# Kernel tuning notes

Measured on AMD Instinct MI355X. Metric: run time of the kernel, lower is better.

## Reference

```python
"""Hybrid autoregressive decoder layer with Hymba-style parallel head groups.

Per layer (pre-RMSNorm everywhere, one shared residual stream):
  h = h + 1/2 * SwiGLU_1(RMSNorm(h))                      (macaron half-step FFN)
  n = RMSNorm(h); u = n @ W_in                            (single combined input projection)
      columns of u are partitioned into two head groups:
        differential attention: 4 heads, q/k = 2 x 64 per head, v = 128 per head
        RWKV-7 time mixing:     8 heads of 64 (r, k, v) + decay / in-context-rate / gate LoRA inputs
  h = h + concat(diff_attn, rwkv7) @ W_out                (single output projection)
  h = h + 1/2 * SwiGLU_2(RMSNorm(h))                      (macaron half-step FFN)
16 learned meta tokens are prepended before the first layer and dropped at the end.

Inputs: x (BATCH, SEQ, D_MODEL) float32; meta_tokens (16, D_MODEL); all other
parameters carry a leading DEPTH axis.  Output: (BATCH, SEQ, D_MODEL).
"""
import math
import jax
import jax.numpy as jnp
from jax import lax

D_MODEL = 1024
BATCH = 2
SEQ = 8192
DEPTH = 1

N_META = 16
Q_BLOCK = 128
ROPE_THETA = 500000.0
NORM_EPS = 1e-6
DA_HEADS = 4
DA_QK_DIM = 64
DA_V_DIM = 2 * DA_QK_DIM
DA_WIDTH = DA_HEADS * DA_V_DIM
DA_QK_WIDTH = DA_HEADS * 2 * DA_QK_DIM
ROPE_DIM = DA_QK_DIM // 4
RW_HEAD = 64
RW_WIDTH = D_MODEL - DA_WIDTH
RW_HEADS = RW_WIDTH // RW_HEAD
D_DECAY_LORA = 64
D_AAA_LORA = 64
D_GATE_LORA = 160
GN_EPS = 64e-5
MIX_WIDTH = DA_WIDTH + RW_WIDTH
DA_IN = 2 * DA_QK_WIDTH + DA_WIDTH
RW_IN = 3 * RW_WIDTH + D_DECAY_LORA + D_AAA_LORA + D_GATE_LORA
N_IN = DA_IN + RW_IN
D_FF = 2816


def rms_norm(x, g, eps=NORM_EPS):
    xf = x.astype(jnp.float32)
    y = xf * lax.rsqrt(jnp.mean(xf * xf, axis=-1, keepdims=True) + eps)
    return (y * g.astype(jnp.float32)).astype(x.dtype)


def swiglu(x, w_gate, w_up, w_down):
    return (jax.nn.silu(x @ w_gate) * (x @ w_up)) @ w_down


def rope_tables(length):
    pos = jnp.arange(length, dtype=jnp.float32)
    inv_freq = ROPE_THETA ** (-jnp.arange(0, ROPE_DIM, 2, dtype=jnp.float32) / ROPE_DIM)
    ang = pos[:, None] * inv_freq[None, :]
    return jnp.cos(ang), jnp.sin(ang)


def apply_partial_rope(x, cos, sin):
    half = ROPE_DIM // 2
    c = cos[None, :, None, None, :].astype(x.dtype)
    s = sin[None, :, None, None, :].astype(x.dtype)
    x1, x2, rest = x[..., :half], x[..., half:ROPE_DIM], x[..., ROPE_DIM:]
    return jnp.concatenate([x1 * c - x2 * s, x2 * c + x1 * s, rest], axis=-1)


def token_shift(u, mix):
    prev = jnp.pad(u, ((0, 0), (1, 0), (0, 0)))[:, :-1]
    return u + (prev - u) * mix


def diff_attention(q, k, v, q_norm, k_norm, lq1, lk1, lq2, lk2, subln, cos, sin, lam_init):
    B, L, _ = q.shape
    q = q.reshape(B, L, DA_HEADS, 2, DA_QK_DIM)
    k = k.reshape(B, L, DA_HEADS, 2, DA_QK_DIM)
    v = v.reshape(B, L, DA_HEADS, DA_V_DIM)
    q = apply_partial_rope(rms_norm(q, q_norm), cos, sin)
    k = apply_partial_rope(rms_norm(k, k_norm), cos, sin)
    f32 = jnp.float32
    lam = (jnp.exp(jnp.sum(lq1.astype(f32) * lk1.astype(f32)))
           - jnp.exp(jnp.sum(lq2.astype(f32) * lk2.astype(f32))) + lam_init)
    kh = jnp.transpose(k, (0, 2, 3, 1, 4))
    vh = jnp.transpose(v, (0, 2, 1, 3))
    nb = L // Q_BLOCK
    qb = jnp.transpose(q, (0, 2, 3, 1, 4)).reshape(B, DA_HEADS, 2, nb, Q_BLOCK, DA_QK_DIM)
    qb = jnp.transpose(qb, (3, 0, 1, 2, 4, 5))
    kpos = jnp.arange(L)
    scale = DA_QK_DIM ** -0.5

    def one_block(args):
        q_blk, bi = args
        s = jnp.einsum('bhcqd,bhckd->bhcqk', q_blk, kh, preferred_element_type=f32) * scale
        qpos = bi * Q_BLOCK + jnp.arange(Q_BLOCK)
        s = jnp.where(kpos[None, :] <= qpos[:, None], s, -jnp.inf)
        p = jax.nn.softmax(s, axis=-1)
        attn = p[:, :, 0] - lam * p[:, :, 1]
        return jnp.einsum('bhqk,bhkd->bhqd', attn.astype(vh.dtype), vh)

    o = lax.map(one_block, (qb, jnp.arange(nb)))
    o = jnp.transpose(o, (1, 0, 3, 2, 4)).reshape(B, L, DA_HEADS, DA_V_DIM)
    o = rms_norm(o, subln) * (1.0 - lam_init)
    return o.reshape(B, L, DA_WIDTH)


def rwkv7_time_mix(r, k, v, w_lo, a_lo, g_lo, w0, w2, a0, a2, g2, k_k, k_a, r_k, ln_w, ln_b):
    B, L, C = r.shape
    f32 = jnp.float32

    def heads(t):
        return t.astype(f32).reshape(B, L, RW_HEADS, RW_HEAD)

    w_log = -jax.nn.softplus(-(w0 + jnp.tanh(w_lo) @ w2).astype(f32)) - 0.5
    decay = jnp.exp(-jnp.exp(w_log))
    a = jax.nn.sigmoid((a0 + a_lo @ a2).astype(f32))
    g = jax.nn.sigmoid(g_lo) @ g2
    kk = heads(k * k_k)
    kk = kk / jnp.maximum(jnp.linalg.norm(kk, axis=-1, keepdims=True), 1e-12)
    k = k.astype(f32) * (1.0 + (a - 1.0) * k_a.astype(f32))
    rh, kh, vh, wh, ah = heads(r), heads(k), heads(v), heads(decay), heads(a)
    a_neg = -kk
    b_vec = kk * ah

    def step(S, inp):
        r_t, w_t, k_t, v_t, an_t, b_t = inp
        sa = jnp.einsum('bhvk,bhk->bhv', S, an_t)
        S = S * w_t[:, :, None, :] + sa[..., None] * b_t[:, :, None, :] + v_t[..., None] * k_t[:, :, None, :]
        return S, jnp.einsum('bhvk,bhk->bhv', S, r_t)

    def seq_major(t):
        return jnp.swapaxes(t, 0, 1)

    S0 = jnp.zeros((B, RW_HEADS, RW_HEAD, RW_HEAD), f32)
    _, y = lax.scan(step, S0, (seq_major(rh), seq_major(wh), seq_major(kh),
                                seq_major(vh), seq_major(a_neg), seq_major(b_vec)))
    y = seq_major(y)
    mu = jnp.mean(y, axis=-1, keepdims=True)
    var = jnp.mean(jnp.square(y - mu), axis=-1, keepdims=True)
    y = ((y - mu) * lax.rsqrt(var + GN_EPS)).reshape(B, L, C) * ln_w.astype(f32) + ln_b.astype(f32)
    bonus = jnp.sum(rh * kh * r_k.astype(f32), axis=-1, keepdims=True) * vh
    out = (y + bonus.reshape(B, L, C)) * g.astype(f32)
    return out.astype(r.dtype)


def setup_inputs(seed: int = 0) -> dict:
    key = jax.random.key(seed)
    ks = jax.random.split(key, 32)
    f = jnp.float32

    def nrm(k, shape, scale):
        return jax.random.normal(k, shape, f) * scale

    def gain(k, shape):
        return 1.0 + 0.02 * jax.random.normal(k, shape, f)

    Dp = DEPTH
    ratio = jnp.arange(RW_WIDTH, dtype=f) / (RW_WIDTH - 1)
    w0_base = -7.0 + 5.0 * ratio ** 0.85 + 0.5
    return {
        "x": nrm(ks[0], (BATCH, SEQ, D_MODEL), 1.0),
        "meta_tokens": nrm(ks[1], (N_META, D_MODEL), 1.0),
        "ffn1_norm": gain(ks[2], (Dp, D_MODEL)),
        "ffn1_w_gate": nrm(ks[3], (Dp, D_MODEL, D_FF), D_MODEL ** -0.5),
        "ffn1_w_up": nrm(ks[4], (Dp, D_MODEL, D_FF), D_MODEL ** -0.5),
        "ffn1_w_down": nrm(ks[5], (Dp, D_FF, D_MODEL), D_FF ** -0.5),
        "mix_norm": gain(ks[6], (Dp, D_MODEL)),
        "w_in": nrm(ks[7], (Dp, D_MODEL, N_IN), D_MODEL ** -0.5),
        "da_q_norm": gain(ks[8], (Dp, DA_QK_DIM)),
        "da_k_norm": gain(ks[9], (Dp, DA_QK_DIM)),
        "da_lambda_q1": nrm(ks[10], (Dp, DA_QK_DIM), 0.1),
        "da_lambda_k1": nrm(ks[11], (Dp, DA_QK_DIM), 0.1),
        "da_lambda_q2": nrm(ks[12], (Dp, DA_QK_DIM), 0.1),
        "da_lambda_k2": nrm(ks[13], (Dp, DA_QK_DIM), 0.1),
        "da_subln": gain(ks[14], (Dp, DA_V_DIM)),
        "rw_shift_mix": jax.random.uniform(ks[15], (Dp, RW_IN), f),
        "rw_w0": w0_base[None, :] + nrm(ks[16], (Dp, RW_WIDTH), 0.1),
        "rw_w2": nrm(ks[17], (Dp, D_DECAY_LORA, RW_WIDTH), 0.1 * D_DECAY_LORA ** -0.5),
        "rw_a0": nrm(ks[18], (Dp, RW_WIDTH), 0.1),
        "rw_a2": nrm(ks[19], (Dp, D_AAA_LORA, RW_WIDTH), 0.1 * D_AAA_LORA ** -0.5),
        "rw_g2": nrm(ks[20], (Dp, D_GATE_LORA, RW_WIDTH), D_GATE_LORA ** -0.5),
        "rw_k_k": 0.85 + nrm(ks[21], (Dp, RW_WIDTH), 0.02),
        "rw_k_a": 1.0 + nrm(ks[22], (Dp, RW_WIDTH), 0.02),
        "rw_r_k": nrm(ks[23], (Dp, RW_HEADS, RW_HEAD), 0.1),
        "rw_ln_w": gain(ks[24], (Dp, RW_WIDTH)),
        "rw_ln_b": nrm(ks[25], (Dp, RW_WIDTH), 0.02),
        "w_out": nrm(ks[26], (Dp, MIX_WIDTH, D_MODEL), MIX_WIDTH ** -0.5),
        "ffn2_norm": gain(ks[27], (Dp, D_MODEL)),
        "ffn2_w_gate": nrm(ks[28], (Dp, D_MODEL, D_FF), D_MODEL ** -0.5),
        "ffn2_w_up": nrm(ks[29], (Dp, D_MODEL, D_FF), D_MODEL ** -0.5),
        "ffn2_w_down": nrm(ks[30], (Dp, D_FF, D_MODEL), D_FF ** -0.5),
    }


def reference(x, meta_tokens, ffn1_norm, ffn1_w_gate, ffn1_w_up, ffn1_w_down, mix_norm, w_in,
              da_q_norm, da_k_norm, da_lambda_q1, da_lambda_k1, da_lambda_q2, da_lambda_k2, da_subln,
              rw_shift_mix, rw_w0, rw_w2, rw_a0, rw_a2, rw_g2, rw_k_k, rw_k_a, rw_r_k, rw_ln_w, rw_ln_b,
              w_out, ffn2_norm, ffn2_w_gate, ffn2_w_up, ffn2_w_down):
    B, T, _ = x.shape
    L = N_META + T
    L_pad = -(-L // Q_BLOCK) * Q_BLOCK
    meta = jnp.broadcast_to(meta_tokens.astype(x.dtype)[None], (B, N_META, D_MODEL))
    h = jnp.concatenate([meta, x], axis=1)
    h = jnp.pad(h, ((0, 0), (0, L_pad - L), (0, 0)))
    cos, sin = rope_tables(L_pad)
    rw_splits = [RW_WIDTH, 2 * RW_WIDTH, 3 * RW_WIDTH,
                 3 * RW_WIDTH + D_DECAY_LORA, 3 * RW_WIDTH + D_DECAY_LORA + D_AAA_LORA]
    for l in range(DEPTH):
        lam_init = 0.8 - 0.6 * math.exp(-0.3 * l)
        h = h + 0.5 * swiglu(rms_norm(h, ffn1_norm[l]), ffn1_w_gate[l], ffn1_w_up[l], ffn1_w_down[l])
        n = rms_norm(h, mix_norm[l])
        u = n @ w_in[l]
        u_da, u_rw = u[..., :DA_IN], u[..., DA_IN:]
        q, k, v = jnp.split(u_da, [DA_QK_WIDTH, 2 * DA_QK_WIDTH], axis=-1)
        u_rw = token_shift(u_rw, rw_shift_mix[l])
        r_rw, k_rw, v_rw, w_lo, a_lo, g_lo = jnp.split(u_rw, rw_splits, axis=-1)
        o_da = diff_attention(q, k, v, da_q_norm[l], da_k_norm[l], da_lambda_q1[l], da_lambda_k1[l],
                              da_lambda_q2[l], da_lambda_k2[l], da_subln[l], cos, sin, lam_init)
        o_rw = rwkv7_time_mix(r_rw, k_rw, v_rw, w_lo, a_lo, g_lo, rw_w0[l], rw_w2[l], rw_a0[l],
                              rw_a2[l], rw_g2[l], rw_k_k[l], rw_k_a[l], rw_r_k[l], rw_ln_w[l], rw_ln_b[l])
        h = h + jnp.concatenate([o_da, o_rw], axis=-1) @ w_out[l]
        h = h + 0.5 * swiglu(rms_norm(h, ffn2_norm[l]), ffn2_w_gate[l], ffn2_w_up[l], ffn2_w_down[l])
    return h[:, N_META:L]
```

## Files before the change

### kernel.hip

```cpp
#include <hip/hip_runtime.h>
#include <hip/hip_cooperative_groups.h>
#include <cstdio>
#include <cstdint>
namespace cg = cooperative_groups;
namespace pg8 {
#define PG8_LAS __attribute__((address_space(3)))
typedef unsigned short bf16_t;
typedef short bf16x8 __attribute__((ext_vector_type(8)));
typedef float f32x4 __attribute__((ext_vector_type(4)));
typedef unsigned u32x4 __attribute__((ext_vector_type(4)));
constexpr int BM = 256, BK = 64, HALF = 128, HTB = HALF * BK * 2  , STAGE_BYTES = 8 * HTB, NXCD = 8, WGM = 8;

__host__ __device__ __forceinline__ int lds_byte(int r, int c) { const int st = (r >> 4) * 2 + (c >> 5), rr = r & 15, cc = c & 31, ob = rr * 64 + cc * 2; return st * 1024 + (ob ^ (((ob >> 9) & 1) << 5)); }
__host__ __device__ __forceinline__ void stage_rc(int b, int& R, int& C) { const int st = b / 1024, sb = b % 1024, swz = sb ^ (((sb >> 9) & 1) << 5); R = (st >> 1) * 16 + swz / 64; C = (st & 1) * 32 + (swz % 64) / 2; }
__host__ __device__ __forceinline__ int perm32(int rho) { const int n = rho >> 4, i = rho & 15; return 8 * (i >> 2) + 4 * n + (i & 3); }

struct Unit { int pm, pn; };
struct Gemm { const bf16_t* A; const bf16_t* Bt; int M, N, K; };

struct StaticOrder {
    int nM, nN, nwg, G, c;
    __host__ __device__ void init(int M, int N, int G_, int c_) { nM = M / BM; nN = N / BM; nwg = nM * nN; G = G_; c = c_; }
    __host__ __device__ bool next(int i, Unit& u) const {
        const long L = (long)i * G + c; if (L >= nwg) return false;
// ... 409 lines not shown
        q += __shfl_xor(q, 1); q += __shfl_xor(q, 2); q += __shfl_xor(q, 4);
        const float rstd = rsqrtf(q * (1.0f / 64) + GN_EPS);
        float o[8];
#pragma unroll
        for (int j = 0; j < 8; ++j) { const float v_ = vc[j] + (vp[j] - vc[j]) * mv[j]; o[j] = (y[j] * rstd * lnw[j] + lnb[j] + beta * v_) * g8[j]; }
        *(u32x4*)(XB + (size_t)m * D + 512 + c0) = pack8(o);
    }
}
#define TAIL_HALF(HALF_, GS_, CI_, BAR1_, BAR2_) do { \
        p6_half(URW, Ab, Gb, Y, XB, args.in[I_SHIFT], args.in[I_KA], args.in[I_RK], args.in[I_LNW], args.in[I_LNB], (HALF_), (CI_) * NWAVES + wave, (GS_) * NWAVES, lane); \
        BAR1_; \
        { pg8::Gemm g{XB, WOUT, M / 2, D, D}; HalfOrder S; S.init(D, (GS_), (CI_), (HALF_), 1); EpiRes E{out, out, XB2, ssq2, 1.0f, (HALF_), 1}; \
          pg8::gemm_phase<EpiRes, HalfOrder, PG8_ALIGN, PG8_SP2>(lds, g, S, E); } \
        BAR2_; \
        { pg8::Gemm g{XB2, W2A, M / 2, 2 * FF, D}; HalfOrder S; S.init(2 * FF, (GS_), (CI_), (HALF_), 0); EpiSwiglu E{TC + (size_t)((HALF_) ? 2 * NT0 * 256 : 0) * FF, ssq2, (HALF_), 1}; \
          pg8::gemm_phase<EpiSwiglu, HalfOrder, PG8_ALIGN, PG8_SP2>(lds, g, S, E); } \
    } while (0)
__device__ __forceinline__ void sub_barrier(unsigned* ctr, unsigned target) {
    asm volatile("s_waitcnt vmcnt(0)" ::: "memory");
    __syncthreads();
    if (threadIdx.x == 0) {
        __builtin_amdgcn_fence(__ATOMIC_RELEASE, "agent"); asm volatile("s_waitcnt vmcnt(0)" ::: "memory");
        __hip_atomic_fetch_add(ctr, 1u, __ATOMIC_RELAXED, __HIP_MEMORY_SCOPE_AGENT);
        unsigned sp = 0;
        while (__hip_atomic_load(ctr, __ATOMIC_RELAXED, __HIP_MEMORY_SCOPE_AGENT) < target) { __builtin_amdgcn_s_sleep(2); if (++sp > (1u << 22)) break; }
        __builtin_amdgcn_fence(__ATOMIC_ACQUIRE, "agent"); asm volatile("s_waitcnt vmcnt(0)" ::: "memory");
    }
    __syncthreads();
}
__device__ __forceinline__ void wait_flag(unsigned* ctr, unsigned target) {
    if (threadIdx.x == 0) {
        unsigned sp = 0;
        while (__hip_atomic_load(ctr, __ATOMIC_RELAXED, __HIP_MEMORY_SCOPE_AGENT) < target) { __builtin_amdgcn_s_sleep(4); if (++sp > (1u << 22)) break; }
        __builtin_amdgcn_fence(__ATOMIC_ACQUIRE, "agent"); asm volatile("s_waitcnt vmcnt(0)" ::: "memory");
    }
    __syncthreads();
}
constexpr int LDS_BYTES = 147456;
constexpr int ATT_KB = 64 * 272, ATT_VB = 128 * 136, ATT_BUF = ATT_KB + ATT_VB;
constexpr int LDS_MISC = 143360;
constexpr int SCAN_STEP_F = 384, SCAN_CH = 32;

__global__ void __launch_bounds__(NTHR, 2) fwd_kernel(Args args) {
    extern __shared__ __attribute__((aligned(16))) unsigned char lds_raw[];
    LAS unsigned char* lds = (LAS unsigned char*)lds_raw;
    const int tid = threadIdx.x, lane = tid & 63, wave = __builtin_amdgcn_readfirstlane(tid >> 6);
    const int G = gridDim.x, bx = blockIdx.x;
    const int gw = bx * NWAVES + wave, NGW = G * NWAVES;
    unsigned char* ws = args.ws;
    bf16* XB = (bf16*)(ws + WS_XB); bf16* TB = (bf16*)(ws + WS_T); bf16* URW = (bf16*)(ws + WS_URW); bf16* UDA = (bf16*)(ws + WS_UDA); bf16* Y = (bf16*)(ws + WS_Y); bf16* TC = (bf16*)(ws + WS_TC);
    bf16* Qb = (bf16*)(ws + WS_Q); bf16* Kb = (bf16*)(ws + WS_K); bf16* Vt = (bf16*)(ws + WS_VT);
    bf16* W1A = (bf16*)(ws + WS_W1A); bf16* W1D = (bf16*)(ws + WS_W1D); bf16* WIN = (bf16*)(ws + WS_WIN); bf16* XB2 = (bf16*)(ws + WS_XB2);
    bf16* W2A = (bf16*)(ws + WS_W2A); bf16* W2D = (bf16*)(ws + WS_W2D);
    bf16* Eb = (bf16*)(ws + WS_E); bf16* Ab = (bf16*)(ws + WS_A); bf16* Gb = (bf16*)(ws + WS_G);
    bf16* WOUT = (bf16*)(ws + WS_WOUT);
    bf16* W2T = (bf16*)(ws + WS_LORA); bf16* A2T = W2T + 512 * 64; bf16* G2T = A2T + 512 * 64;
    unsigned char* sm = ws + WS_SMALL;
    float* ssq0 = (float*)(sm + SM_SSQ0); float* ssq1 = (float*)(sm + SM_SSQ1); float* ssq2 = (float*)(sm + SM_SSQ2); float* INV = (float*)(sm + SM_BETA);
    bf16* XBM = (bf16*)(sm + SM_XBM); bf16* XBM2 = (bf16*)(sm + SM_XBM2); bf16* TM = (bf16*)(sm + SM_TM);
    float* ssqm0 = (float*)(sm + SM_SSQM0); float* ssqm1 = (float*)(sm + SM_SSQM1); float* misc = (float*)(sm + SM_MISC); unsigned* qctr = (unsigned*)(misc + 16);
    const float* x = args.in[I_X];
    float* out = args.out;
    if (tid < 4) ((LAS unsigned*)(lds + LDS_MISC + 64))[tid] = 0u;
    __syncthreads();
    const XcdBarrier xbar = xcd_barrier_post((unsigned*)(sm + SM_BAR), (volatile LAS unsigned*)(lds + LDS_MISC + 64));
    if (bx >= 64 && tid == 0) (void)xb_add(&((unsigned*)(sm + SM_BAR) + 4096)[XB_XCNT(xbar.x)], 1u);

    {
        LAS float* scr = (LAS float*)(lds + wave * 16640);
        constexpr int IT_G = (D / 64) * (FF / 64);
        for (int it = gw; it < 2 * IT_G; it += NGW) {
            if (it < IT_G) transpose_item(args.in[I_F1G], D, FF, W1A, args.in[I_F1N], 1, scr, it, lane);
            else transpose_item(args.in[I_F1U], D, FF, W1A, args.in[I_F1N], 2, scr, it - IT_G, lane);
        }
        for (int m = gw; m < M; m += NGW) row_to_bf16(x + (size_t)m * D, XB + (size_t)m * D, ssq0 + m, lane);
        if (gw < NMETA) row_to_bf16(args.in[I_META] + (size_t)gw * D, XBM + (size_t)gw * D, ssqm0 + gw, lane);
        const int gt = bx * NTHR + tid, NGT = G * NTHR;
        for (int i = gt; i < M; i += NGT) { ssq1[i] = 0.f; ssq2[i] = 0.f; }
        if (gt < 16) ssqm1[gt] = 0.f;
        if (gt == 0) { qctr[0] = 0u; qctr[1] = 0u; }
        for (int i = gt; i < 512 * 64; i += NGT) { const int n = i >> 6, k = i & 63; W2T[i] = (bf16)f2bf(args.in[I_W2][k * 512 + n]); A2T[i] = (bf16)f2bf(args.in[I_A2][k * 512 + n]); }
        for (int i = gt; i < 512 * 160; i += NGT) { const int n = i / 160, k = i % 160; G2T[i] = (bf16)f2bf(args.in[I_G2][k * 512 + n]); }
        if (gw == 0) {
            const float s1 = wave_sum(args.in[I_LQ1][lane] * args.in[I_LK1][lane]), s2 = wave_sum(args.in[I_LQ2][lane] * args.in[I_LK2][lane]);
            if (lane == 0) misc[0] = expf(s1) - expf(s2) + 0.2f;
        }
    }
    xcd_barrier(xbar);

    {
        const int mw1 = (G == 256) ? (bx >= 128 ? (bx - 128) * NWAVES + wave : (1 << 30)) : gw, ms1 = (G == 256) ? 128 * NWAVES : NGW;
        for (int hc = mw1; hc < FF / 16; hc += ms1) {
            const int grow = (hc >> 3) * 256 + (hc & 7) * 16;
            const f32x4 ag = mm16(XBM, D, W1A + (size_t)grow * D, D, D, lane), au = mm16(XBM, D, W1A + (size_t)(grow + 128) * D, D, D, lane);
#pragma unroll
            for (int e = 0; e < 4; ++e) { const int row = 4 * (lane >> 4) + e; const float rs = rsqrtf(ssqm0[row] * (1.0f / D) + NORM_EPS); const float g = ag[e] * rs, up = au[e] * rs;
                TM[row * FF + hc * 16 + (lane & 15)] = (bf16)f2bf(g * sigmoidf_(g) * up); }
        }
        pg8::Gemm g{XB, W1A, M, 2 * FF, D}; pg8::StaticOrder S; S.init(M, 2 * FF, G, bx);
        EpiSwiglu E{TB, ssq0, 0, 0};
        pg8::gemm_phase<EpiSwiglu, pg8::StaticOrder, PG8_ALIGN, PG8_SP2>(lds, g, S, E);
        if (G == 256 ? bx >= 128 : true) {
            LAS float* scr = (LAS float*)(lds + wave * 16640);
            constexpr int IT_D = (FF / 64) * (D / 64), IT_IN = (D / 64) * ((NIN + 63) / 64), IT_O = (D / 64) * (D / 64), NIT = IT_D + IT_IN + IT_O;
            const int nb = (G == 256) ? 128 : G, b0 = (G == 256) ? 128 : 0;
            for (int it = (bx - b0) * NWAVES + wave; it < NIT; it += nb * NWAVES) {
                int r = it;
                if (r < IT_D) { transpose_item(args.in[I_F1D], FF, D, W1D, nullptr, 0, scr, r, lane); continue; } r -= IT_D;
                if (r < IT_IN) { transpose_item(args.in[I_WIN], D, NIN, WIN, args.in[I_MIXN], 0, scr, r, lane); continue; } r -= IT_IN;
                transpose_item(args.in[I_WOUT], D, D, WOUT, nullptr, 0, scr, r, lane);
            }
        }
    }
    xcd_barrier(xbar);

    {
        for (int cb = bx; cb < D / 16; cb += G) {
            f32x4 a = mm16(TM + 352 * wave, FF, W1D + (size_t)cb * 16 * FF + 352 * wave, FF, 352, lane);
            LAS f32x4* red = (LAS f32x4*)lds;
            red[wave * 64 + lane] = a;
            __syncthreads();
            if (wave == 0) {
#pragma unroll
                for (int w8 = 1; w8 < 8; ++w8) a += red[w8 * 64 + lane];
#pragma unroll
                for (int e = 0; e < 4; ++e) { const int row = 4 * (lane >> 4) + e, col = cb * 16 + (lane & 15); const float h = args.in[I_META][row * D + col] + 0.5f * a[e];
                    XBM2[row * D + col] = (bf16)f2bf(h); float s = h * h; s += __shfl_xor(s, 1); s += __shfl_xor(s, 2); s += __shfl_xor(s, 4); s += __shfl_xor(s, 8);
                    if ((lane & 15) == 0) atomicAdd(ssqm1 + row, s); }
            }
            __syncthreads();
        }
        pg8::Gemm g{TB, W1D, M, D, FF}; pg8::StaticOrder S; S.init(M, D, G, bx);
        EpiRes E{x, out, XB, ssq1, 0.5f, 0, 0};
        pg8::gemm_phase<EpiRes, pg8::StaticOrder, PG8_ALIGN, PG8_SP2>(lds, g, S, E);
    }
    xcd_barrier(xbar);

    {
        const int mw3 = (G == 256) ? (bx >= 128 ? (bx - 128) * NWAVES + wave : (1 << 30)) : gw, ms3 = (G == 256) ? 128 * NWAVES : NGW;
        for (int cb = mw3; cb < NIN / 16; cb += ms3) {
            const f32x4 a = mm16(XBM2, D, WIN + (size_t)cb * 16 * D, D, D, lane);
#pragma unroll
            for (int e = 0; e < 4; ++e) { const int row = 4 * (lane >> 4) + e, col = cb * 16 + (lane & 15); const float rs = rsqrtf(ssqm1[row] * (1.0f / D) + NORM_EPS);
                const bf16 v = (bf16)f2bf(a[e] * rs);
#pragma unroll
                for (int b = 0; b < BATCH; ++b) { const int pr = b * LP + row; if (col < DAW) UDA[(size_t)pr * DAW + col] = v; else URW[(size_t)pr * RWW + col - DAW] = v; } }
        }
        pg8::Gemm g{XB, WIN, M, NINP, D}; pg8::StaticOrder S; S.init(M, NINP, G, bx);
        EpiU E{UDA, URW, ssq1};
        pg8::gemm_phase<EpiU, pg8::StaticOrder, PG8_ALIGN, PG8_SP2>(lds, g, S, E);
    }
    xcd_barrier(xbar);

    {
        {
            const int e8 = lane & 7, d0 = e8 * 8, grp = lane >> 3, hh = grp >> 1, cc = grp & 1;
            float qn[8], kn[8];
#pragma unroll
            for (int j = 0; j < 8; ++j) { qn[j] = args.in[I_QN][d0 + j]; kn[j] = args.in[I_KN][d0 + j]; }
            float kmix[8], kkc8[8];
#pragma unroll
            for (int j = 0; j < 8; ++j) { kmix[j] = args.in[I_SHIFT][512 + 8 * lane + j]; kkc8[j] = args.in[I_KK][8 * lane + j]; }
            const double invf[8] = {1.0, 0.19392274474868576, 0.03760603093086393, 0.007292664737217109, 0.001414213562373095, 0.0002742481756762073, 5.318295896944988e-05, 1.031338537721246e-05};
            for (int pr = gw; pr < PR; pr += NGW) {
                const int b = pr / LP, p = pr - b * LP;
                const bf16* urow = UDA + (size_t)pr * DAW;
                float q[8], k[8];
                unpack8(*(const u32x4*)(urow + 8 * lane), q); unpack8(*(const u32x4*)(urow + 512 + 8 * lane), k);
                float sq = 0.f, sk = 0.f;
#pragma unroll
                for (int j = 0; j < 8; ++j) { sq += q[j] * q[j]; sk += k[j] * k[j]; }
                sq += __shfl_xor(sq, 1); sq += __shfl_xor(sq, 2); sq += __shfl_xor(sq, 4);
                sk += __shfl_xor(sk, 1); sk += __shfl_xor(sk, 2); sk += __shfl_xor(sk, 4);
                const float rq = rsqrtf(sq * (1.0f / 64) + NORM_EPS), rk = rsqrtf(sk * (1.0f / 64) + NORM_EPS);
#pragma unroll
                for (int j = 0; j < 8; ++j) { q[j] *= rq * qn[j]; k[j] *= rk * kn[j]; }
#pragma unroll
                for (int j = 0; j < 8; ++j) {
                    const float qo = __shfl_xor(q[j], 1), ko = __shfl_xor(k[j], 1);
                    if (e8 < 2) {
                        double rev = (double)p * invf[j] * 0.15915494309189535; rev -= floor(rev);
                        const float rf = (float)rev, cs = __builtin_amdgcn_cosf(rf), sn = __builtin_amdgcn_sinf(rf);
                        if (e8 == 0) { q[j] = q[j] * cs - qo * sn; k[j] = k[j] * cs - ko * sn; }
                        else         { q[j] = q[j] * cs + qo * sn; k[j] = k[j] * cs + ko * sn; }
                    }
                }
#pragma unroll
                for (int j = 0; j < 8; ++j) q[j] *= 0.18033688011112042f;
                const size_t o = ((size_t)(b * 4 + hh) * VP + p) * 128 + cc * 64 + d0;
                *(u32x4*)(Qb + o) = pack8(q); *(u32x4*)(Kb + o) = pack8(k);
                {
                    const bf16* rrow = URW + (size_t)pr * RWW + 512 + 8 * lane;
                    float kc[8], kp8[8];
                    unpack8(*(const u32x4*)rrow, kc);
                    if (p > 0) unpack8(*(const u32x4*)(rrow - RWW), kp8); else {
#pragma unroll
                        for (int j = 0; j < 8; ++j) kp8[j] = 0.f; }
                    float ss = 0.f;
#pragma unroll
                    for (int j = 0; j < 8; ++j) { const float kv = (kc[j] + (kp8[j] - kc[j]) * kmix[j]) * kkc8[j]; ss += kv * kv; }
                    ss += __shfl_xor(ss, 1); ss += __shfl_xor(ss, 2); ss += __shfl_xor(ss, 4);
                    if (e8 == 0) INV[(size_t)pr * 8 + grp] = 1.0f / fmaxf(sqrtf(ss), 1e-12f);
                }
            }
        }
        {
            LAS unsigned short* tile = (LAS unsigned short*)lds;
            for (int it = bx; it < BATCH * (VP / 64); it += G) {
                const int b = it / (VP / 64), p0 = (it % (VP / 64)) * 64;
#pragma unroll
                for (int i = 0; i < 8; ++i) {
                    const int id = tid + NTHR * i, row = id >> 6, c16 = id & 63;
                    u32x4 v = {0u, 0u, 0u, 0u};
                    if (p0 + row < LP) v = *(const u32x4*)(UDA + (size_t)(b * LP + p0 + row) * DAW + 1024 + c16 * 8);
                    *(LAS u32x4*)(tile + row * 520 + c16 * 8) = v;
                }
                __syncthreads();
                {
                    unsigned w[32];
#pragma unroll
                    for (int pp = 0; pp < 32; ++pp) w[pp] = (unsigned)tile[(2 * pp) * 520 + tid] | ((unsigned)tile[(2 * pp + 1) * 520 + tid] << 16);
                    u32x4* dst = (u32x4*)(Vt + ((size_t)(b * 4 + (tid >> 7)) * 128 + (tid & 127)) * VP + p0);
#pragma unroll
                    for (int i = 0; i < 8; ++i) { u32x4 o; o.x = w[4 * i]; o.y = w[4 * i + 1]; o.z = w[4 * i + 2]; o.w = w[4 * i + 3]; dst[i] = o; }
                }
                __syncthreads();
            }
        }
        {
            const int r16 = lane & 15, q4 = lane >> 4;
            const float* mixp = args.in[I_SHIFT];
            for (int it2 = wave * G + bx; it2 < 2 * (PR / 16); it2 += NGW) {
                const int rg = it2 >> 1, cb0 = (it2 & 1) * 16;
                const int pr = rg * 16 + r16, p = pr % LP;
                const bf16* cur = URW + (size_t)pr * RWW; const bf16* prv = cur - RWW;
                bf16x8 Aw[2], Aa[2], Ag[5];
#pragma unroll
                for (int s = 0; s < 9; ++s) {
                    const int col = (s < 2) ? (1536 + 32 * s + 8 * q4) : (s < 4) ? (1600 + 32 * (s - 2) + 8 * q4) : (1664 + 32 * (s - 4) + 8 * q4);
                    float c8[8], p8[8];
                    unpack8(*(const u32x4*)(cur + col), c8);
                    if (p > 0) unpack8(*(const u32x4*)(prv + col), p8); else {
#pragma unroll
                        for (int j = 0; j < 8; ++j) p8[j] = 0.f; }
#pragma unroll
                    for (int j = 0; j < 8; ++j) { float v = c8[j] + (p8[j] - c8[j]) * mixp[col + j];
                        if (s < 2) v = tanhf(v); else if (s >= 4) v = sigmoidf_(v);
                        c8[j] = v; }
                    const u32x4 w = pack8(c8); const bf16x8 f = __builtin_bit_cast(bf16x8, w);
                    if (s < 2) Aw[s] = f; else if (s < 4) Aa[s - 2] = f; else Ag[s - 4] = f;
                }
                for (int cb = cb0; cb < cb0 + 16; ++cb) {
                    const int n = cb * 16 + r16;
                    f32x4 aw = {0.f, 0.f, 0.f, 0.f}, aa = aw, ag = aw;
#pragma unroll
                    for (int s = 0; s < 2; ++s) { aw = mfma16(Aw[s], *(const bf16x8*)(W2T + n * 64 + 32 * s + 8 * q4), aw); aa = mfma16(Aa[s], *(const bf16x8*)(A2T + n * 64 + 32 * s + 8 * q4), aa); }
#pragma unroll
                    for (int s = 0; s < 5; ++s) ag = mfma16(Ag[s], *(const bf16x8*)(G2T + n * 160 + 32 * s + 8 * q4), ag);
                    const float w0 = args.in[I_W0][n], a0 = args.in[I_A0][n];
#pragma unroll
                    for (int e = 0; e < 4; ++e) {
                        const size_t o = (size_t)(rg * 16 + 4 * q4 + e) * 512 + n;
                        Eb[o] = (bf16)f2bf(0.6065306597126334f * sigmoidf_(w0 + aw[e]));
                        Ab[o] = (bf16)f2bf(sigmoidf_(a0 + aa[e]));
                        Gb[o] = (bf16)f2bf(ag[e]);
                    }
                }
            }
        }
    }
    xcd_barrier(xbar);

    {
        if (bx < 64) {
            const int chain = bx >> 2, quarter = bx & 3, b = chain >> 3, h = chain & 7;
            constexpr int SC2 = 16, OPF = 320, NC2 = LP / SC2;
            static_assert(NC2 * SC2 == LP && (NC2 & 1) == 1, "chunking");
            constexpr int CF = (NMETA + NT0 * 256) / SC2 - 1;
            static_assert((CF & 1) == 0 && (NMETA + NT0 * 256) % SC2 == 0, "flag chunk must be handled in the second half of a loop iteration");
            LAS float* OP = (LAS float*)lds;
            LAS unsigned short* RB = (LAS unsigned short*)(lds + 40960);
            LAS unsigned char* SP = lds + 45056;
            if (wave >= 4) {
                const int lw = wave - 4, li = lane >> 4, lq = lane & 15, c4 = h * 64 + 4 * lq;
                const float* mixp = args.in[I_SHIFT];
                const f32x4 mix_r = *(const f32x4*)(mixp + c4), mix_k = *(const f32x4*)(mixp + 512 + c4), mix_v = *(const f32x4*)(mixp + 1024 + c4);
                const f32x4 kkc = *(const f32x4*)(args.in[I_KK] + c4), kac = *(const f32x4*)(args.in[I_KA] + c4);
                struct LSet { u32x2 rc, rp, kc, kp, vc, vp, e, a; float iv; };
                LSet s0, s1;
                const bf16* ubase = URW + (size_t)b * LP * RWW + c4; const bf16* ebase = Eb + (size_t)b * LP * 512 + c4; const bf16* abase = Ab + (size_t)b * LP * 512 + c4; const float* ibase = INV + (size_t)b * LP * 8 + h;
                bf16* ybase = Y + (size_t)b * T * 512 + h * 64 + 16 * quarter + 4 * (lane >> 4);
                unsigned* halfflag = (unsigned*)(sm + SM_BAR) + SUBW + 64 * 7;
#define UNPK4_(w_) ((f32x4){bflo((w_).x), bfhi((w_).x), bflo((w_).y), bfhi((w_).y)})
#define SCAN_LOAD(S_, c_) do { const int p_ = (c_) * SC2 + 4 * lw + li; const int pm_ = p_ > 0 ? p_ - 1 : 0; const bf16* u_ = ubase + (size_t)p_ * RWW; const bf16* um_ = ubase + (size_t)pm_ * RWW; \
        S_.rc = *(const u32x2*)u_; S_.kc = *(const u32x2*)(u_ + 512); S_.vc = *(const u32x2*)(u_ + 1024); S_.rp = *(const u32x2*)um_; S_.kp = *(const u32x2*)(um_ + 512); S_.vp = *(const u32x2*)(um_ + 1024); \
        S_.e = *(const u32x2*)(ebase + (size_t)p_ * 512); S_.a = *(const u32x2*)(abase + (size_t)p_ * 512); S_.iv = ibase[(size_t)p_ * 8]; } while (0)
#define SCAN_PROC(S_, c_) do { const int p_ = (c_) * SC2 + 4 * lw + li; const float pz_ = p_ == 0 ? 0.f : 1.f;     \
        const f32x4 rc_ = UNPK4_(S_.rc), kc_ = UNPK4_(S_.kc), vc_ = UNPK4_(S_.vc), rp_ = UNPK4_(S_.rp) * pz_, kq_ = UNPK4_(S_.kp) * pz_, vp_ = UNPK4_(S_.vp) * pz_, e_ = UNPK4_(S_.e), a_ = UNPK4_(S_.a); \
        const f32x4 r_ = rc_ + (rp_ - rc_) * mix_r, k_ = kc_ + (kq_ - kc_) * mix_k, v_ = vc_ + (vp_ - vc_) * mix_v; \
        const f32x4 kk_ = k_ * kkc * S_.iv, kpv_ = k_ * ((a_ - 1.0f) * kac + 1.0f); \
        const f32x4 w_ = {__expf(-e_.x), __expf(-e_.y), __expf(-e_.z), __expf(-e_.w)}; \
        LAS float* dst_ = OP + ((c_) & 1) * (SC2 * OPF) + (4 * lw + li) * OPF + 4 * lq; \
        *(LAS f32x4*)dst_ = w_; *(LAS f32x4*)(dst_ + 64) = -kk_; *(LAS f32x4*)(dst_ + 128) = kk_ * a_; *(LAS f32x4*)(dst_ + 192) = kpv_; *(LAS f32x4*)(dst_ + 256) = v_; \
        *(LAS u32x2*)(RB + ((c_) & 1) * (SC2 * 64) + (4 * lw + li) * 64 + 4 * lq) = (u32x2){pk2(r_.x, r_.y), pk2(r_.z, r_.w)}; } while (0)
#define SCAN_YPASS(c_) do { _Pragma("unroll") for (int i_ = 0; i_ < 4; ++i_) { const int st_ = 4 * lw + i_, p_ = (c_) * SC2 + st_; \
        const LAS unsigned char* sp_ = SP + ((c_) & 1) * 36864 + (st_ * 16 + (lane & 15)) * 144 + 16 * (lane >> 4); const LAS unsigned short* rb_ = RB + ((c_) & 1) * (SC2 * 64) + st_ * 64 + 8 * (lane >> 4); \
        f32x4 acc_ = {0.f, 0.f, 0.f, 0.f}; \
        acc_ = mfma16(*(const LAS bf16x8*)sp_, *(const LAS bf16x8*)rb_, acc_); acc_ = mfma16(*(const LAS bf16x8*)(sp_ + 64), *(const LAS bf16x8*)(rb_ + 32), acc_); \
        if ((lane & 15) == 0 && p_ >= NMETA) *(u32x2*)(ybase + (size_t)(p_ - NMETA) * 512) = (u32x2){pk2(acc_.x, acc_.y), pk2(acc_.z, acc_.w)}; } } while (0)
                SCAN_LOAD(s0, 0); SCAN_LOAD(s1, 1); SCAN_PROC(s0, 0); SCAN_LOAD(s0, 2);
                __syncthreads();
                for (int c = 0; c < NC2; c += 2) {
                    if (c == CF + 2 && wave == 4 && lane == 0) {
                        __builtin_amdgcn_fence(__ATOMIC_RELEASE, "agent"); asm volatile("s_waitcnt vmcnt(0)" ::: "memory");
                        __hip_atomic_fetch_add(halfflag, 1u, __ATOMIC_RELAXED, __HIP_MEMORY_SCOPE_AGENT);
                    }
                    if (c >= 1) SCAN_YPASS(c - 1);
                    if (c + 1 < NC2) { SCAN_PROC(s1, c + 1); if (c + 3 < NC2) SCAN_LOAD(s1, c + 3); }
                    __syncthreads();
                    if (c + 1 < NC2) {
                        SCAN_YPASS(c);
                        if (c == CF) asm volatile("s_waitcnt vmcnt(0)" ::: "memory");
                        if (c + 2 < NC2) { SCAN_PROC(s0, c + 2); if (c + 4 < NC2) SCAN_LOAD(s0, c + 4); }
                        __syncthreads();
                    }
                }
                SCAN_YPASS(NC2 - 1);
#undef SCAN_LOAD
#undef UNPK4_
#undef SCAN_PROC
#undef SCAN_YPASS
            } else {
                const int rr = lane >> 4, kq = lane & 15, vrow = 16 * quarter + 4 * wave + rr;
                f32x4 S = {0.f, 0.f, 0.f, 0.f};
                __builtin_amdgcn_s_setprio(3);
                __syncthreads();
                for (int c = 0; c < NC2; ++c) {
                    const LAS float* cb = OP + (c & 1) * (SC2 * OPF);
                    LAS unsigned char* spw = SP + (c & 1) * 36864 + (4 * wave + rr) * 144 + 8 * kq;
                    f32x4 w = ((const LAS f32x4*)cb)[kq], an = ((const LAS f32x4*)(cb + 64))[kq], bv = ((const LAS f32x4*)(cb + 128))[kq], kp = ((const LAS f32x4*)(cb + 192))[kq];
                    float vv = cb[256 + vrow];
#define SB_ __builtin_amdgcn_sched_barrier(0)
#pragma unroll
                    for (int st = 0; st < SC2; ++st) {
                        const bool more = st + 1 < SC2;
                        const LAS float* sp = cb + (more ? st + 1 : st) * OPF;
                        f32x4 nw = w, nan_ = an, nbv = bv, nkp = kp; float nvv = vv;
                        f32x2 t = S.zw * an.zw; SB_;
                        t = S.xy * an.xy + t; SB_;
                        f32x2 u01 = kp.xy * vv; SB_;
                        float x = t.x + t.y; SB_;
                        f32x2 u23 = kp.zw * vv; SB_;
                        u01 = S.xy * w.xy + u01; SB_;
                        x += dpp_f(x, 0); SB_;
                        u23 = S.zw * w.zw + u23; SB_;
                        if (more) nw = ((const LAS f32x4*)sp)[kq]; SB_;
                        x += dpp_f(x, 1); SB_;
                        if (more) nan_ = ((const LAS f32x4*)(sp + 64))[kq]; SB_;
                        if (more) nbv = ((const LAS f32x4*)(sp + 128))[kq]; SB_;
                        x += dpp_f(x, 2); SB_;
                        if (more) nkp = ((const LAS f32x4*)(sp + 192))[kq]; SB_;
                        if (more) nvv = sp[256 + vrow]; SB_;
                        x += dpp_f(x, 3); SB_;
                        S.xy = bv.xy * x + u01; SB_;
                        S.zw = bv.zw * x + u23; SB_;
                        *(LAS u32x2*)(spw + st * 2304) = (u32x2){pk2(S.x, S.y), pk2(S.z, S.w)}; SB_;
                        w = nw; an = nan_; bv = nbv; kp = nkp; vv = nvv;
                    }
#undef SB_
                    __syncthreads();
                }
                __builtin_amdgcn_s_setprio(0);
            }
            __syncthreads();
        }
        if (bx >= 64) {
            const float lam = misc[0];
            LAS unsigned* shu = (LAS unsigned*)(lds + LDS_MISC);
            const int c = wave >> 2, qg = wave & 3, r32 = lane & 31, hh = lane >> 5;
            for (;;) {
                if (tid == 0) shu[0] = atomicAdd(qctr, 1u);
                __syncthreads();
                const unsigned un = shu[0];
                if (un >= 512u) break;
                const int qi = (un < 16u * NT0) ? (2 * NT0 - 1) - (int)(un >> 3) : 63 - (int)((un - 16u * NT0) >> 3), bh = (int)(un & 7u), b = bh >> 2, h = bh & 3;
                const int qbase = NMETA + 128 * qi + 32 * qg, qpos = qbase + r32;
                const bf16* qrow = Qb + ((size_t)bh * VP + qpos) * 128 + c * 64 + 8 * hh;
                bf16x8 qf[4];
#pragma unroll
                for (int s = 0; s < 4; ++s) qf[s] = *(const bf16x8*)(qrow + 16 * s);
                f32x16 o[4];
#pragma unroll
                for (int d = 0; d < 4; ++d)
#pragma unroll
                    for (int e = 0; e < 16; ++e) o[d][e] = 0.f;
                float mrun = -1e30f, lsum = 0.f;
                const int ntiles = 2 * qi + 3;
                const bf16* ksrc[2]; const bf16* vsrc[2]; int kdst[2], vdst[2];
#pragma unroll
                for (int ii = 0; ii < 2; ++ii) { const int id = tid + NTHR * ii;
                    ksrc[ii] = Kb + ((size_t)bh * VP + (id >> 4)) * 128 + (id & 15) * 8; kdst[ii] = (id >> 4) * 272 + (id & 15) * 16;
                    vsrc[ii] = Vt + ((size_t)bh * 128 + (id >> 3)) * VP + (id & 7) * 8; vdst[ii] = ATT_KB + (id >> 3) * 136 + (id & 7) * 16; }
                u32x4 kr[2], vr[2];
#define ATT_LOAD(j_) do { _Pragma("unroll") for (int ii = 0; ii < 2; ++ii) { kr[ii] = *(const u32x4*)(ksrc[ii] + (size_t)(j_) * 64 * 128); vr[ii] = *(const u32x4*)(vsrc[ii] + (j_) * 64); } } while (0)
#define ATT_WRITE(j_) do { LAS unsigned char* bb_ = lds + ((j_) & 1) * ATT_BUF; _Pragma("unroll") for (int ii = 0; ii < 2; ++ii) { *(LAS u32x4*)(bb_ + kdst[ii]) = kr[ii]; \
        *(LAS u32x2*)(bb_ + vdst[ii]) = (u32x2){vr[ii].x, vr[ii].y}; *(LAS u32x2*)(bb_ + vdst[ii] + 8) = (u32x2){vr[ii].z, vr[ii].w}; } } while (0)
                ATT_LOAD(0); ATT_WRITE(0);
                __syncthreads();
                for (int j = 0; j < ntiles; ++j) {
                    if (j + 1 < ntiles) ATT_LOAD(j + 1);
                    if (64 * j <= qbase + 31) {
                        const LAS unsigned char* kb_ = lds + (j & 1) * ATT_BUF + r32 * 272 + c * 128 + hh * 16;
                        const LAS unsigned char* vb_ = lds + (j & 1) * ATT_BUF + ATT_KB + r32 * 136 + hh * 8;
                        f32x16 s0, s1;
#pragma unroll
                        for (int e = 0; e < 16; ++e) { s0[e] = 0.f; s1[e] = 0.f; }
#pragma unroll
                        for (int s = 0; s < 4; ++s) { s0 = mfma32(*(const LAS bf16x8*)(kb_ + s * 32), qf[s], s0); s1 = mfma32(*(const LAS bf16x8*)(kb_ + 32 * 272 + s * 32), qf[s], s1); }
                        if (64 * j + 63 > qbase) {
#pragma unroll
                            for (int e = 0; e < 16; ++e) { const int key = 64 * j + (e & 3) + 8 * (e >> 2) + 4 * hh; if (key > qpos) s0[e] = -1e30f; if (key + 32 > qpos) s1[e] = -1e30f; }
                        }
                        float tm = fmaxf(s0[0], s1[0]);
#pragma unroll
                        for (int e = 1; e < 16; ++e) tm = fmaxf(tm, fmaxf(s0[e], s1[e]));
                        tm = fmaxf(tm, __shfl_xor(tm, 32));
                        const float mnew = fmaxf(mrun, tm), alpha = __builtin_amdgcn_exp2f(mrun - mnew); mrun = mnew;
                        float rsum = 0.f;
#pragma unroll
                        for (int e = 0; e < 16; ++e) { s0[e] = __builtin_amdgcn_exp2f(s0[e] - mnew); s1[e] = __builtin_amdgcn_exp2f(s1[e] - mnew); rsum += s0[e] + s1[e]; }
                        lsum = lsum * alpha + rsum;
                        if (__builtin_amdgcn_ballot_w64(alpha != 1.0f) != 0ull) {
#pragma unroll
                            for (int d = 0; d < 4; ++d) o[d] = o[d] * alpha;
                        }
                        bf16x8 pf[4];
#pragma unroll
                        for (int s = 0; s < 4; ++s) { u32x4 w;
                            if (s < 2) { w.x = pk2(s0[8 * s], s0[8 * s + 1]); w.y = pk2(s0[8 * s + 2], s0[8 * s + 3]); w.z = pk2(s0[8 * s + 4], s0[8 * s + 5]); w.w = pk2(s0[8 * s + 6], s0[8 * s + 7]); }
                            else { const int t = s - 2; w.x = pk2(s1[8 * t], s1[8 * t + 1]); w.y = pk2(s1[8 * t + 2], s1[8 * t + 3]); w.z = pk2(s1[8 * t + 4], s1[8 * t + 5]); w.w = pk2(s1[8 * t + 6], s1[8 * t + 7]); }
                            pf[s] = __builtin_bit_cast(bf16x8, w); }
#pragma unroll
                        for (int d = 0; d < 4; ++d)
#pragma unroll
                            for (int s = 0; s < 4; ++s) {
                                const u32x2 lo = *(const LAS u32x2*)(vb_ + d * 32 * 136 + s * 32), hi = *(const LAS u32x2*)(vb_ + d * 32 * 136 + s * 32 + 16);
                                const u32x4 vv = {lo.x, lo.y, hi.x, hi.y};
                                o[d] = mfma32(__builtin_bit_cast(bf16x8, vv), pf[s], o[d]);
                            }
                    }
                    if (j + 1 < ntiles) ATT_WRITE(j + 1);
                    __syncthreads();
                }
#undef ATT_LOAD
#undef ATT_WRITE
                lsum += __shfl_xor(lsum, 32);
                const float inv = 1.0f / lsum;
                LAS float* X = (LAS float*)lds;
                if (c == 1) {
#pragma unroll
                    for (int d = 0; d < 4; ++d)
#pragma unroll
                        for (int e = 0; e < 16; ++e) X[((qg * 4 + d) * 16 + e) * 64 + lane] = o[d][e] * inv;
                }
                __syncthreads();
// ... 72 lines not shown
```

Before: 1.507 ms.

## Split LoRA decay/gate phase so RWKV scan overlaps the tail via flag

The phase that computes q/k norm+RoPE, the V transpose and the decay/in-context-rate/gate LoRA outputs is split in two. Only a prefix of row groups (65×16 positions per batch) is computed before the grid barrier. The remaining LoRA rows are computed after the barrier by workgroups 64 and up, which then signal an atomic flag. The scan workgroups (bx<64) start right after the barrier and spin-wait on that flag only when they reach the chunk that needs the later rows, so the LoRA tail overlaps the early scan. This adds a spin-wait with a bounded timeout and duplicated code, and risks stalls or missed data if the flag arrives late.

```diff
diff --git a/kernel.hip b/kernel.hip
--- a/kernel.hip
+++ b/kernel.hip
@@ -585,18 +585,23 @@
     }
     xcd_barrier(xbar);
 
-    {
-        {
+    constexpr int PFXG = 65, PFX = PFXG * 16;
+    unsigned* p4flag = (unsigned*)(sm + SM_BAR) + SUBW + 64 * 6;
+    { constexpr int pass = 0;
+        const int wg0 = pass ? bx - 64 : bx, nwg = pass ? G - 64 : G;
+        int zo = 0; asm volatile("" : "+s"(zo));
+        if (pass == 0) {
             const int e8 = lane & 7, d0 = e8 * 8, grp = lane >> 3, hh = grp >> 1, cc = grp & 1;
             float qn[8], kn[8];
 #pragma unroll
-            for (int j = 0; j < 8; ++j) { qn[j] = args.in[I_QN][d0 + j]; kn[j] = args.in[I_KN][d0 + j]; }
+            for (int j = 0; j < 8; ++j) { qn[j] = args.in[I_QN][d0 + j + zo]; kn[j] = args.in[I_KN][d0 + j + zo]; }
             float kmix[8], kkc8[8];
 #pragma unroll
-            for (int j = 0; j < 8; ++j) { kmix[j] = args.in[I_SHIFT][512 + 8 * lane + j]; kkc8[j] = args.in[I_KK][8 * lane + j]; }
+            for (int j = 0; j < 8; ++j) { kmix[j] = args.in[I_SHIFT][512 + 8 * lane + j + zo]; kkc8[j] = args.in[I_KK][8 * lane + j + zo]; }
             const double invf[8] = {1.0, 0.19392274474868576, 0.03760603093086393, 0.007292664737217109, 0.001414213562373095, 0.0002742481756762073, 5.318295896944988e-05, 1.031338537721246e-05};
-            for (int pr = gw; pr < PR; pr += NGW) {
-                const int b = pr / LP, p = pr - b * LP;
+            const int np = LP, p00 = 0;
+            for (int i = wg0 * NWAVES + wave; i < BATCH * np; i += nwg * NWAVES) {
+                const int b = i / np, p = p00 + (i - b * np), pr = b * LP + p;
                 const bf16* urow = UDA + (size_t)pr * DAW;
                 float q[8], k[8];
                 unpack8(*(const u32x4*)(urow + 8 * lane), q); unpack8(*(const u32x4*)(urow + 512 + 8 * lane), k);
@@ -637,9 +642,9 @@
                 }
             }
         }
-        {
+        if (pass == 0) {
             LAS unsigned short* tile = (LAS unsigned short*)lds;
-            for (int it = bx; it < BATCH * (VP / 64); it += G) {
+            for (int it = wg0; it < BATCH * (VP / 64); it += nwg) {
                 const int b = it / (VP / 64), p0 = (it % (VP / 64)) * 64;
 #pragma unroll
                 for (int i = 0; i < 8; ++i) {
@@ -663,8 +668,9 @@
         {
             const int r16 = lane & 15, q4 = lane >> 4;
             const float* mixp = args.in[I_SHIFT];
-            for (int it2 = wave * G + bx; it2 < 2 * (PR / 16); it2 += NGW) {
-                const int rg = it2 >> 1, cb0 = (it2 & 1) * 16;
+            const int ng = pass ? LP / 16 - PFXG : PFXG, g00 = pass ? PFXG : 0;
+            for (int it2 = wave * nwg + wg0; it2 < 2 * BATCH * ng; it2 += nwg * NWAVES) {
+                const int j2 = it2 >> 1, b2 = j2 / ng, rg = b2 * (LP / 16) + g00 + (j2 - b2 * ng), cb0 = (it2 & 1) * 16;
                 const int pr = rg * 16 + r16, p = pr % LP;
                 const bf16* cur = URW + (size_t)pr * RWW; const bf16* prv = cur - RWW;
                 bf16x8 Aw[2], Aa[2], Ag[5];
@@ -701,8 +707,139 @@
                 }
             }
         }
+        if (pass == 1) {
+            asm volatile("s_waitcnt vmcnt(0)" ::: "memory");
+            __syncthreads();
+            if (tid == 0) { __builtin_amdgcn_fence(__ATOMIC_RELEASE, "agent"); asm volatile("s_waitcnt vmcnt(0)" ::: "memory"); __hip_atomic_fetch_add(p4flag, 1u, __ATOMIC_RELAXED, __HIP_MEMORY_SCOPE_AGENT); }
+        }
     }
     xcd_barrier(xbar);
+    if (bx >= 64) { constexpr int pass = 1;
+        const int wg0 = pass ? bx - 64 : bx, nwg = pass ? G - 64 : G;
+        int zo = 0; asm volatile("" : "+s"(zo));
+        if (pass == 0) {
+            const int e8 = lane & 7, d0 = e8 * 8, grp = lane >> 3, hh = grp >> 1, cc = grp & 1;
+            float qn[8], kn[8];
+#pragma unroll
+            for (int j = 0; j < 8; ++j) { qn[j] = args.in[I_QN][d0 + j + zo]; kn[j] = args.in[I_KN][d0 + j + zo]; }
+            float kmix[8], kkc8[8];
+#pragma unroll
+            for (int j = 0; j < 8; ++j) { kmix[j] = args.in[I_SHIFT][512 + 8 * lane + j + zo]; kkc8[j] = args.in[I_KK][8 * lane + j + zo]; }
+            const double invf[8] = {1.0, 0.19392274474868576, 0.03760603093086393, 0.007292664737217109, 0.001414213562373095, 0.0002742481756762073, 5.318295896944988e-05, 1.031338537721246e-05};
+            const int np = LP, p00 = 0;
+            for (int i = wg0 * NWAVES + wave; i < BATCH * np; i += nwg * NWAVES) {
+                const int b = i / np, p = p00 + (i - b * np), pr = b * LP + p;
+                const bf16* urow = UDA + (size_t)pr * DAW;
+                float q[8], k[8];
+                unpack8(*(const u32x4*)(urow + 8 * lane), q); unpack8(*(const u32x4*)(urow + 512 + 8 * lane), k);
+                float sq = 0.f, sk = 0.f;
+#pragma unroll
+                for (int j = 0; j < 8; ++j) { sq += q[j] * q[j]; sk += k[j] * k[j]; }
+                sq += __shfl_xor(sq, 1); sq += __shfl_xor(sq, 2); sq += __shfl_xor(sq, 4);
+                sk += __shfl_xor(sk, 1); sk += __shfl_xor(sk, 2); sk += __shfl_xor(sk, 4);
+                const float rq = rsqrtf(sq * (1.0f / 64) + NORM_EPS), rk = rsqrtf(sk * (1.0f / 64) + NORM_EPS);
+#pragma unroll
+                for (int j = 0; j < 8; ++j) { q[j] *= rq * qn[j]; k[j] *= rk * kn[j]; }
+#pragma unroll
+                for (int j = 0; j < 8; ++j) {
+                    const float qo = __shfl_xor(q[j], 1), ko = __shfl_xor(k[j], 1);
+                    if (e8 < 2) {
+                        double rev = (double)p * invf[j] * 0.15915494309189535; rev -= floor(rev);
+                        const float rf = (float)rev, cs = __builtin_amdgcn_cosf(rf), sn = __builtin_amdgcn_sinf(rf);
+                        if (e8 == 0) { q[j] = q[j] * cs - qo * sn; k[j] = k[j] * cs - ko * sn; }
+                        else         { q[j] = q[j] * cs + qo * sn; k[j] = k[j] * cs + ko * sn; }
+                    }
+                }
+#pragma unroll
+                for (int j = 0; j < 8; ++j) q[j] *= 0.18033688011112042f;
+                const size_t o = ((size_t)(b * 4 + hh) * VP + p) * 128 + cc * 64 + d0;
+                *(u32x4*)(Qb + o) = pack8(q); *(u32x4*)(Kb + o) = pack8(k);
+                {
+                    const bf16* rrow = URW + (size_t)pr * RWW + 512 + 8 * lane;
+                    float kc[8], kp8[8];
+                    unpack8(*(const u32x4*)rrow, kc);
+                    if (p > 0) unpack8(*(const u32x4*)(rrow - RWW), kp8); else {
+#pragma unroll
+                        for (int j = 0; j < 8; ++j) kp8[j] = 0.f; }
+                    float ss = 0.f;
+#pragma unroll
+                    for (int j = 0; j < 8; ++j) { const float kv = (kc[j] + (kp8[j] - kc[j]) * kmix[j]) * kkc8[j]; ss += kv * kv; }
+                    ss += __shfl_xor(ss, 1); ss += __shfl_xor(ss, 2); ss += __shfl_xor(ss, 4);
+                    if (e8 == 0) INV[(size_t)pr * 8 + grp] = 1.0f / fmaxf(sqrtf(ss), 1e-12f);
+                }
+            }
+        }
+        if (pass == 0) {
+            LAS unsigned short* tile = (LAS unsigned short*)lds;
+            for (int it = wg0; it < BATCH * (VP / 64); it += nwg) {
+                const int b = it / (VP / 64), p0 = (it % (VP / 64)) * 64;
+#pragma unroll
+                for (int i = 0; i < 8; ++i) {
+                    const int id = tid + NTHR * i, row = id >> 6, c16 = id & 63;
+                    u32x4 v = {0u, 0u, 0u, 0u};
+                    if (p0 + row < LP) v = *(const u32x4*)(UDA + (size_t)(b * LP + p0 + row) * DAW + 1024 + c16 * 8);
+                    *(LAS u32x4*)(tile + row * 520 + c16 * 8) = v;
+                }
+                __syncthreads();
+                {
+                    unsigned w[32];
+#pragma unroll
+                    for (int pp = 0; pp < 32; ++pp) w[pp] = (unsigned)tile[(2 * pp) * 520 + tid] | ((unsigned)tile[(2 * pp + 1) * 520 + tid] << 16);
+                    u32x4* dst = (u32x4*)(Vt + ((size_t)(b * 4 + (tid >> 7)) * 128 + (tid & 127)) * VP + p0);
+#pragma unroll
+                    for (int i = 0; i < 8; ++i) { u32x4 o; o.x = w[4 * i]; o.y = w[4 * i + 1]; o.z = w[4 * i + 2]; o.w = w[4 * i + 3]; dst[i] = o; }
+                }
+                __syncthreads();
+            }
+        }
+        {
+            const int r16 = lane & 15, q4 = lane >> 4;
+            const float* mixp = args.in[I_SHIFT];
+            const int ng = pass ? LP / 16 - PFXG : PFXG, g00 = pass ? PFXG : 0;
+            for (int it2 = wave * nwg + wg0; it2 < 2 * BATCH * ng; it2 += nwg * NWAVES) {
+                const int j2 = it2 >> 1, b2 = j2 / ng, rg = b2 * (LP / 16) + g00 + (j2 - b2 * ng), cb0 = (it2 & 1) * 16;
+                const int pr = rg * 16 + r16, p = pr % LP;
+                const bf16* cur = URW + (size_t)pr * RWW; const bf16* prv = cur - RWW;
+                bf16x8 Aw[2], Aa[2], Ag[5];
+#pragma unroll
+                for (int s = 0; s < 9; ++s) {
+                    const int col = (s < 2) ? (1536 + 32 * s + 8 * q4) : (s < 4) ? (1600 + 32 * (s - 2) + 8 * q4) : (1664 + 32 * (s - 4) + 8 * q4);
+                    float c8[8], p8[8];
+                    unpack8(*(const u32x4*)(cur + col), c8);
+                    if (p > 0) unpack8(*(const u32x4*)(prv + col), p8); else {
+#pragma unroll
+                        for (int j = 0; j < 8; ++j) p8[j] = 0.f; }
+#pragma unroll
+                    for (int j = 0; j < 8; ++j) { float v = c8[j] + (p8[j] - c8[j]) * mixp[col + j];
+                        if (s < 2) v = tanhf(v); else if (s >= 4) v = sigmoidf_(v);
+                        c8[j] = v; }
+                    const u32x4 w = pack8(c8); const bf16x8 f = __builtin_bit_cast(bf16x8, w);
+                    if (s < 2) Aw[s] = f; else if (s < 4) Aa[s - 2] = f; else Ag[s - 4] = f;
+                }
+                for (int cb = cb0; cb < cb0 + 16; ++cb) {
+                    const int n = cb * 16 + r16;
+                    f32x4 aw = {0.f, 0.f, 0.f, 0.f}, aa = aw, ag = aw;
+#pragma unroll
+                    for (int s = 0; s < 2; ++s) { aw = mfma16(Aw[s], *(const bf16x8*)(W2T + n * 64 + 32 * s + 8 * q4), aw); aa = mfma16(Aa[s], *(const bf16x8*)(A2T + n * 64 + 32 * s + 8 * q4), aa); }
+#pragma unroll
+                    for (int s = 0; s < 5; ++s) ag = mfma16(Ag[s], *(const bf16x8*)(G2T + n * 160 + 32 * s + 8 * q4), ag);
+                    const float w0 = args.in[I_W0][n], a0 = args.in[I_A0][n];
+#pragma unroll
+                    for (int e = 0; e < 4; ++e) {
+                        const size_t o = (size_t)(rg * 16 + 4 * q4 + e) * 512 + n;
+                        Eb[o] = (bf16)f2bf(0.6065306597126334f * sigmoidf_(w0 + aw[e]));
+                        Ab[o] = (bf16)f2bf(sigmoidf_(a0 + aa[e]));
+                        Gb[o] = (bf16)f2bf(ag[e]);
+                    }
+                }
+            }
+        }
+        if (pass == 1) {
+            asm volatile("s_waitcnt vmcnt(0)" ::: "memory");
+            __syncthreads();
+            if (tid == 0) { __builtin_amdgcn_fence(__ATOMIC_RELEASE, "agent"); asm volatile("s_waitcnt vmcnt(0)" ::: "memory"); __hip_atomic_fetch_add(p4flag, 1u, __ATOMIC_RELAXED, __HIP_MEMORY_SCOPE_AGENT); }
+        }
+    }
 
     {
         if (bx < 64) {
@@ -743,7 +880,13 @@
         if ((lane & 15) == 0 && p_ >= NMETA) *(u32x2*)(ybase + (size_t)(p_ - NMETA) * 512) = (u32x2){pk2(acc_.x, acc_.y), pk2(acc_.z, acc_.w)}; } } while (0)
                 SCAN_LOAD(s0, 0); SCAN_LOAD(s1, 1); SCAN_PROC(s0, 0); SCAN_LOAD(s0, 2);
                 __syncthreads();
+                static_assert(((PFXG - 3) & 1) == 0 && PFXG - 3 > 0, "flag wait chunk");
                 for (int c = 0; c < NC2; c += 2) {
+                    if (c == PFXG - 3) {
+                        unsigned sp4 = 0;
+                        while (__hip_atomic_load(p4flag, __ATOMIC_RELAXED, __HIP_MEMORY_SCOPE_AGENT) < (unsigned)(G - 64)) { __builtin_amdgcn_s_sleep(2); if (++sp4 > (1u << 22)) break; }
+                        __builtin_amdgcn_fence(__ATOMIC_ACQUIRE, "agent");
+                    }
                     if (c == CF + 2 && wave == 4 && lane == 0) {
                         __builtin_amdgcn_fence(__ATOMIC_RELEASE, "agent"); asm volatile("s_waitcnt vmcnt(0)" ::: "memory");
                         __hip_atomic_fetch_add(halfflag, 1u, __ATOMIC_RELAXED, __HIP_MEMORY_SCOPE_AGENT);
```

New measurement: 1.487 ms. No clear change (-1.4%).
